# Performance work log

Measured on AMD Instinct MI355X. Metric: run time of the kernel, lower is better.

Reference implementation:

```python
"""Two layers of a conditioned hybrid decoder trunk (Hymba-style parallel head groups).

Each layer (macaron, pre-RMSNorm, adaLN shift/scale/gate from the conditioning vector c):
  h = h + 1/2 * gate1 * SwiGLU_1(mod1(RMSNorm(h)))
  h = h + gate2 * W_out[ SGU_heads(P) || DilatedAttn_heads(P) ],  P = mod2(RMSNorm(h)) @ W_in
  h = h + 1/2 * gate3 * SwiGLU_2(mod3(RMSNorm(h)))
followed by one final RMSNorm.

Mixer A: chunked causal spatial gating unit (gMLP): u * (tril(W_s) v + b) inside 128-position chunks, 4 heads of 128 channels.
Mixer B: causal LongNet mixture of dilated sliding-window attentions, 8 heads of 64 with rotary; each head runs the
(window, dilation) patterns (128,1), (512,4), (2048,16) on residue-class subsequences (keys gathered by stride) and the
branch outputs are combined weighted by their softmax denominators.

Inputs: x (BATCH, SEQ, D_MODEL), c (BATCH, D_MODEL), per-layer stacked weights. Output: (BATCH, SEQ, D_MODEL).
"""
import math
import jax, jax.numpy as jnp
from jax import lax

D_MODEL = 1024
BATCH = 8
SEQ = 4096
DEPTH = 2

MIX_WIDTH = D_MODEL
SGU_WIDTH = MIX_WIDTH // 2
SGU_HEADS = 4
SGU_HEAD_DIM = SGU_WIDTH // SGU_HEADS
CHUNK = 128
ATT_WIDTH = MIX_WIDTH - SGU_WIDTH
ATT_HEADS = 8
ATT_HEAD_DIM = ATT_WIDTH // ATT_HEADS
DILATED_PATTERNS = ((128, 1), (512, 4), (2048, 16))
ATT_BLOCK = 128
ROPE_THETA = 10000.0
D_FF = 2816
IN_WIDTH = 2 * SGU_WIDTH + 3 * ATT_WIDTH
N_ADA = 9
EPS = 1e-6


def rmsnorm(x, g):
    xf = x.astype(jnp.float32)
    y = xf * lax.rsqrt(jnp.mean(xf * xf, axis=-1, keepdims=True) + EPS)
    return (y * g.astype(jnp.float32)).astype(x.dtype)


def modulate(h, shift, scale):
    return h * (1.0 + scale[:, None, :]) + shift[:, None, :]


def swiglu(y, w_gate, w_up, w_down):
    return (jax.nn.silu(y @ w_gate) * (y @ w_up)) @ w_down


def rope_tables(S, dh, dtype):
    inv = ROPE_THETA ** (-jnp.arange(0, dh, 2, dtype=jnp.float32) / dh)
    ang = jnp.arange(S, dtype=jnp.float32)[:, None] * inv[None, :]
    ang = jnp.concatenate([ang, ang], axis=-1)
    return jnp.cos(ang)[:, None, :].astype(dtype), jnp.sin(ang)[:, None, :].astype(dtype)


def apply_rope(t, cos, sin):
    half = t.shape[-1] // 2
    rot = jnp.concatenate([-t[..., half:], t[..., :half]], axis=-1)
    return t * cos + rot * sin


def spatial_gating(u, v, ln_g, ln_b, w_s, b_s):
    """Chunked causal gMLP spatial gating. u, v: (B,S,H,dh); w_s: (H,CHUNK,CHUNK); b_s: (H,CHUNK)."""
    B, S, H, dh = u.shape
    u = jax.nn.gelu(u)
    v = jax.nn.gelu(v)
    vf = v.astype(jnp.float32)
    mu = jnp.mean(vf, axis=-1, keepdims=True)
    var = jnp.mean(jnp.square(vf - mu), axis=-1, keepdims=True)
    vn = ((vf - mu) * lax.rsqrt(var + EPS)).astype(v.dtype) * ln_g + ln_b
    vc = vn.reshape(B, S // CHUNK, CHUNK, H, dh)
    causal = jnp.tril(jnp.ones((CHUNK, CHUNK), dtype=bool))
    ws = jnp.where(causal[None], w_s, jnp.zeros_like(w_s))
    z = jnp.einsum('hij,bnjhc->bnihc', ws, vc) + b_s.T[None, None, :, :, None]
    return u * z.reshape(B, S, H, dh)


def dilated_branch(q, k, v, window, dil):
    """Causal dilated sliding-window attention: query t attends t - i*dil, i = 0..window//dil.
    q,k,v: (B,S,H,dh). Returns output (B,S,H,dh) f32 and log-sum-exp (B,S,H) f32."""
    B, S, H, dh = q.shape
    n_back = window // dil
    span = dil * ATT_BLOCK
    S_pad = -(-S // span) * span
    L = S_pad // dil
    nb = L // ATT_BLOCK

    def to_blocks(t):
        t = jnp.pad(t, ((0, 0), (0, S_pad - S), (0, 0), (0, 0)))
        t = t.reshape(B, L, dil, H, dh).transpose(0, 2, 3, 1, 4)
        return t.reshape(B, dil, H, nb, ATT_BLOCK, dh)

    def with_prev(t):
        prev = jnp.concatenate([jnp.zeros_like(t[:, :, :, :1]), t[:, :, :, :-1]], axis=3)
        return jnp.concatenate([prev, t], axis=4)

    qb = to_blocks(q)
    kk = with_prev(to_blocks(k))
    vv = with_prev(to_blocks(v))
    s = jnp.einsum('brhnqd,brhnkd->brhnqk', qb, kk,
                   preferred_element_type=jnp.float32) * (1.0 / math.sqrt(dh))
    qi = jnp.arange(ATT_BLOCK)[:, None]
    ki = jnp.arange(2 * ATT_BLOCK)[None, :]
    diff = qi + ATT_BLOCK - ki
    band = (diff >= 0) & (diff <= n_back)
    valid = (jnp.arange(nb)[:, None, None] > 0) | (ki[None] >= ATT_BLOCK)
    mask = band[None] & valid
    s = jnp.where(mask, s, -jnp.inf)
    m = jnp.max(s, axis=-1, keepdims=True)
    p = jnp.exp(s - m)
    den = jnp.sum(p, axis=-1, keepdims=True)
    o = jnp.einsum('brhnqk,brhnkd->brhnqd', p, vv.astype(jnp.float32)) / den
    lse = (m + jnp.log(den))[..., 0]
    o = o.reshape(B, dil, H, L, dh).transpose(0, 3, 1, 2, 4).reshape(B, S_pad, H, dh)[:, :S]
    lse = lse.reshape(B, dil, H, L).transpose(0, 3, 1, 2).reshape(B, S_pad, H)[:, :S]
    return o, lse


def dilated_mixture(q, k, v):
    outs, lses = [], []
    for window, dil in DILATED_PATTERNS:
        o, lse = dilated_branch(q, k, v, window, dil)
        outs.append(o)
        lses.append(lse)
    w = jax.nn.softmax(jnp.stack(lses, axis=0), axis=0)
    o = jnp.sum(w[..., None] * jnp.stack(outs, axis=0), axis=0)
    return o.astype(q.dtype)


def setup_inputs(seed: int = 0) -> dict:
    key = jax.random.key(seed)
    ks = jax.random.split(key, 20)
    f32 = jnp.float32
    nrm = lambda k, shape, scale: jax.random.normal(k, shape, f32) * scale
    return {
        "x": nrm(ks[0], (BATCH, SEQ, D_MODEL), 1.0),
        "c": nrm(ks[1], (BATCH, D_MODEL), 1.0),
        "ada_w": nrm(ks[2], (DEPTH, D_MODEL, N_ADA * D_MODEL), D_MODEL ** -0.5),
        "ada_b": nrm(ks[3], (DEPTH, N_ADA * D_MODEL), 0.02),
        "norm_g": 1.0 + nrm(ks[4], (DEPTH, 3, D_MODEL), 0.02),
        "ffn1_wg": nrm(ks[5], (DEPTH, D_MODEL, D_FF), D_MODEL ** -0.5),
        "ffn1_wu": nrm(ks[6], (DEPTH, D_MODEL, D_FF), D_MODEL ** -0.5),
        "ffn1_wd": nrm(ks[7], (DEPTH, D_FF, D_MODEL), D_FF ** -0.5),
        "ffn2_wg": nrm(ks[8], (DEPTH, D_MODEL, D_FF), D_MODEL ** -0.5),
        "ffn2_wu": nrm(ks[9], (DEPTH, D_MODEL, D_FF), D_MODEL ** -0.5),
        "ffn2_wd": nrm(ks[10], (DEPTH, D_FF, D_MODEL), D_FF ** -0.5),
        "w_in": nrm(ks[11], (DEPTH, D_MODEL, IN_WIDTH), D_MODEL ** -0.5),
        "sgu_ln_g": 1.0 + nrm(ks[12], (DEPTH, SGU_HEADS, SGU_HEAD_DIM), 0.02),
        "sgu_ln_b": nrm(ks[13], (DEPTH, SGU_HEADS, SGU_HEAD_DIM), 0.02),
        "sgu_w": nrm(ks[14], (DEPTH, SGU_HEADS, CHUNK, CHUNK), CHUNK ** -0.5),
        "sgu_b": 1.0 + nrm(ks[15], (DEPTH, SGU_HEADS, CHUNK), 0.02),
        "w_out": nrm(ks[16], (DEPTH, MIX_WIDTH, D_MODEL), MIX_WIDTH ** -0.5),
        "final_g": 1.0 + nrm(ks[17], (D_MODEL,), 0.02),
    }


def reference(x, c, ada_w, ada_b, norm_g, ffn1_wg, ffn1_wu, ffn1_wd, ffn2_wg, ffn2_wu, ffn2_wd,
              w_in, sgu_ln_g, sgu_ln_b, sgu_w, sgu_b, w_out, final_g):
    B, S, D = x.shape
    cos, sin = rope_tables(S, ATT_HEAD_DIM, x.dtype)
    c_act = jax.nn.silu(c)
    h = x
    for l in range(DEPTH):
        mod = c_act @ ada_w[l] + ada_b[l]
        sh1, sc1, g1, sh2, sc2, g2, sh3, sc3, g3 = jnp.split(mod, N_ADA, axis=-1)

        y = modulate(rmsnorm(h, norm_g[l, 0]), sh1, sc1)
        h = h + 0.5 * g1[:, None, :] * swiglu(y, ffn1_wg[l], ffn1_wu[l], ffn1_wd[l])

        y = modulate(rmsnorm(h, norm_g[l, 1]), sh2, sc2)
        proj = y @ w_in[l]
        u_a, v_a, q_b, k_b, v_b = jnp.split(
            proj, [SGU_WIDTH, 2 * SGU_WIDTH, 2 * SGU_WIDTH + ATT_WIDTH, 2 * SGU_WIDTH + 2 * ATT_WIDTH], axis=-1)
        u_a = u_a.reshape(B, S, SGU_HEADS, SGU_HEAD_DIM)
        v_a = v_a.reshape(B, S, SGU_HEADS, SGU_HEAD_DIM)
        out_a = spatial_gating(u_a, v_a, sgu_ln_g[l], sgu_ln_b[l], sgu_w[l], sgu_b[l])
        q_b = apply_rope(q_b.reshape(B, S, ATT_HEADS, ATT_HEAD_DIM), cos, sin)
        k_b = apply_rope(k_b.reshape(B, S, ATT_HEADS, ATT_HEAD_DIM), cos, sin)
        v_b = v_b.reshape(B, S, ATT_HEADS, ATT_HEAD_DIM)
        out_b = dilated_mixture(q_b, k_b, v_b)
        mixed = jnp.concatenate([out_a.reshape(B, S, SGU_WIDTH), out_b.reshape(B, S, ATT_WIDTH)], axis=-1)
        h = h + g2[:, None, :] * (mixed @ w_out[l])

        y = modulate(rmsnorm(h, norm_g[l, 2]), sh3, sc3)
        h = h + 0.5 * g3[:, None, :] * swiglu(y, ffn2_wg[l], ffn2_wu[l], ffn2_wd[l])
    return rmsnorm(h, final_g)
```

## Files before the change

### kernel.hip

```cpp
#include <hip/hip_runtime.h>
#include <hip/hip_cooperative_groups.h>
#include <cstdio>
namespace cg = cooperative_groups;

#define LAS __attribute__((address_space(3)))
#define DI __device__ __forceinline__
typedef unsigned short bf16_t;
typedef short bf16x8 __attribute__((ext_vector_type(8)));
typedef short s16x4 __attribute__((ext_vector_type(4)));
typedef float f32x4 __attribute__((ext_vector_type(4)));
typedef float f32x2 __attribute__((ext_vector_type(2)));
typedef float f32x16 __attribute__((ext_vector_type(16)));
typedef unsigned u32x4 __attribute__((ext_vector_type(4)));
typedef unsigned u32x2 __attribute__((ext_vector_type(2)));

constexpr int DM = 1024, NB = 8, SEQ = 4096, MTOK = NB * SEQ, FF = 2816, INW = 2560, NADA = 9;
constexpr int NTHR = 512;
constexpr float EPS = 1e-6f;

constexpr size_t SZ_UP = (size_t)2 * FF * DM * 2;
constexpr size_t SZ_DN = (size_t)DM * FF * 2;
constexpr size_t SZ_IN = (size_t)INW * DM * 2;
constexpr size_t SZ_OUT = (size_t)DM * DM * 2;
constexpr size_t WS_UP = 0;
// ... 9 lines not shown
constexpr size_t WS_H = WS_MIX + (size_t)MTOK * DM * 2;
constexpr size_t WS_BUP = WS_H + (size_t)MTOK * DM * 2;
constexpr size_t WS_BIN = WS_BUP + (size_t)4 * 8 * 2 * FF * 4;
constexpr size_t WS_BAR = WS_BIN + (size_t)2 * 8 * INW * 4;
constexpr size_t WS_SSQ = WS_BAR + 16384;
constexpr size_t ZERO_BYTES = 16384 + (size_t)7 * MTOK * 4;
constexpr size_t WS_END = WS_BAR + ZERO_BYTES;

struct Params {
    const float *x, *c, *ada_w, *ada_b, *norm_g, *f1g, *f1u, *f1d, *f2g, *f2u, *f2d, *w_in, *sgu_ln_g, *sgu_ln_b, *sgu_w, *sgu_b, *w_out, *final_g;
    float* out; unsigned char* ws;
};

DI int launder_v(int x) { asm volatile("" : "+v"(x)); return x; }
template <class T> DI T* launder_p(T* q) { size_t z = 0; asm volatile("" : "+s"(z)); return (T*)((unsigned char*)q + z); }
DI float bf2f(unsigned short v) { return __uint_as_float((unsigned)v << 16); }
DI unsigned short f2bf(float f) { unsigned u = __float_as_uint(f); u += 0x7fffu + ((u >> 16) & 1u); return (unsigned short)(u >> 16); }
DI unsigned cvt_pk_bf16(float lo, float hi) { unsigned r; asm("v_cvt_pk_bf16_f32 %0, %1, %2" : "=v"(r) : "v"(lo), "v"(hi)); return r; }
DI float fast_exp2(float x) { return __builtin_amdgcn_exp2f(x); }
DI float fast_rcp(float x) { return __builtin_amdgcn_rcpf(x); }
DI float silu_f(float x) { return x * fast_rcp(1.0f + fast_exp2(-1.4426950409f * x)); }
DI float gelu_tanh_f(float x) { const float t = 0.7978845608f * (x + 0.044715f * x * x * x); return x * fast_rcp(1.0f + fast_exp2(-2.8853900818f * t)); }

namespace pg8 {
constexpr int BM = 256, BK = 64, HALF = 128, HTB = HALF * BK * 2, STAGE_BYTES = 8 * HTB, NXCD = 8, WGM = 8;
DI int lds_byte(int r, int c) { const int st = (r >> 4) * 2 + (c >> 5), rr = r & 15, cc = c & 31, ob = rr * 64 + cc * 2; return st * 1024 + (ob ^ (((ob >> 9) & 1) << 5)); }
DI void stage_rc(int b, int& R, int& C) { const int st = b / 1024, sb = b % 1024, swz = sb ^ (((sb >> 9) & 1) << 5); R = (st >> 1) * 16 + swz / 64; C = (st & 1) * 32 + (swz % 64) / 2; }
DI int perm32(int rho) { const int n = rho >> 4, i = rho & 15; return 8 * (i >> 2) + 4 * n + (i & 3); }
struct Unit { int pm, pn; };
struct Gemm { const bf16_t* A; const bf16_t* Bt; int M, N, K; };
struct StaticOrder {
    int nM, nN, nwg, G, c;
    DI void init(int M, int N, int G_, int c_) { nM = M / BM; nN = N / BM; nwg = nM * nN; G = G_; c = c_; }
    DI bool next(int i, Unit& u) const {
        const long L = (long)i * G + c; if (L >= nwg) return false;
        int wgid = (int)L; { const int q = nwg / NXCD, r = nwg % NXCD, xcd = wgid % NXCD, off = wgid / NXCD; wgid = (xcd < r ? xcd * (q + 1) : r * (q + 1) + (xcd - r) * q) + off; }
        const int nig = WGM * nN, gid = wgid / nig, fm = gid * WGM, gsz = (nM - fm) < WGM ? (nM - fm) : WGM;
        u.pm = fm + ((wgid % nig) % gsz); u.pn = (wgid % nig) / gsz; return true;
    }
};

template <class Epi>
DI void gemm_phase(LAS unsigned char* lds, const Gemm g, const StaticOrder& S, const Epi& E) {
    const int tid = launder_v(threadIdx.x), wid = __builtin_amdgcn_readfirstlane(tid >> 6), lane = tid & 63, wr = wid >> 2, wc = wid & 3, fr = lane & 15, fq = lane >> 4;
    const int K = g.K, nt = K / BK;
    unsigned voffA[2], voffB[2];
#pragma unroll
    for (int i = 0; i < 2; ++i) { int R, C; stage_rc(tid * 16 + i * 8192, R, C); const int Rb = Epi::PERM ? ((R & ~31) + perm32(R & 31)) : R;
        voffA[i] = (unsigned)(R * K + C) * 2u; voffB[i] = (unsigned)(Rb * K + C) * 2u; }
    const size_t kstep = (size_t)(BK * 2);
    const size_t hstep = (size_t)HALF * K * 2;
    const size_t tstep = 2 * hstep;
    const unsigned ldsw = (unsigned)wid * 1024u;
    const int aoff = lds_byte(wr * 64 + fr, fq * 8), boff = lds_byte(wc * 32 + fr, fq * 8);
#define PG8_SA(b, h) (((b) * 2 + (h)) * HTB)
#define PG8_SB(b, h) ((4 + (b) * 2 + (h)) * HTB)
#define PG8_STAGE(bufoff, gbase, voff) do { _Pragma("unroll") for (int _i = 0; _i < 2; ++_i) \
        __builtin_amdgcn_global_load_lds((const unsigned*)((const char*)(gbase) + (voff)[_i]), (LAS unsigned*)(lds + (bufoff) + ldsw + _i * 8192), 16, 0, 0); } while (0)
#define PG8_LDA(dst, b, h) do { _Pragma("unroll") for (int m = 0; m < 4; ++m) _Pragma("unroll") for (int k = 0; k < 2; ++k) dst[m][k] = *(const LAS bf16x8*)(lds + PG8_SA(b, h) + aoff + m * 2048 + k * 1024); } while (0)
// ... 127 lines not shown
                const u32x4 q = hb[it];
                f32x4 h0 = {__uint_as_float(q.x << 16), __uint_as_float(q.x & 0xffff0000u), __uint_as_float(q.y << 16), __uint_as_float(q.y & 0xffff0000u)};
                f32x4 h1 = {__uint_as_float(q.z << 16), __uint_as_float(q.z & 0xffff0000u), __uint_as_float(q.w << 16), __uint_as_float(q.w & 0xffff0000u)};
                h0 += gv0 * acc[ai][bj][m][0]; h1 += gv1 * acc[ai][bj][m][1];
                rs[it] += h0[0] * h0[0] + h0[1] * h0[1] + h0[2] * h0[2] + h0[3] * h0[3] + h1[0] * h1[0] + h1[1] * h1[1] + h1[2] * h1[2] + h1[3] * h1[3];
                u32x4 wh; wh.x = cvt_pk_bf16(h0[0], h0[1]); wh.y = cvt_pk_bf16(h0[2], h0[3]); wh.z = cvt_pk_bf16(h1[0], h1[1]); wh.w = cvt_pk_bf16(h1[2], h1[3]);
                *(u32x4*)(hout + off) = wh;
                if (has_y) { const f32x4 a0 = h0 * gm0, a1 = h1 * gm1;
                    u32x4 wy; wy.x = cvt_pk_bf16(a0[0], a0[1]); wy.y = cvt_pk_bf16(a0[2], a0[3]); wy.z = cvt_pk_bf16(a1[0], a1[1]); wy.w = cvt_pk_bf16(a1[2], a1[3]);
                    *(u32x4*)(ynext + off) = wy; }
            }
            __builtin_amdgcn_sched_barrier(0);
        }
#pragma unroll
        for (int it = 0; it < 8; ++it) {
            float v = rs[it]; v += __shfl_xor(v, 16); v += __shfl_xor(v, 32);
            if (fq == 0) (void)__hip_atomic_fetch_add(ssqn + row0 + (it >> 2) * 128 + (it & 3) * 16, v, __ATOMIC_RELAXED, __HIP_MEMORY_SCOPE_AGENT);
        }
    }
};
struct EpiIn {
    static constexpr bool PERM = true;
    bf16_t* P; const float* rope; const float* ssq; const float* bias;
    DI void operator()(const f32x4 (&acc)[2][2][4][2], const pg8::Unit& u, int wr, int wc, int fr, int fq) const {
        const int row0 = u.pm * 256 + wr * 64 + fr, col0 = u.pn * 256 + wc * 32 + 8 * fq, kind = u.pn >> 1, b = (u.pm * 256) / SEQ;
        const int i0 = 16 * (wc & 1) + 4 * fq;
        const bool is_rope = (kind == 2 || kind == 3);
        const float* bp = bias + (size_t)b * INW + col0;
        const f32x4 bv00 = *(const f32x4*)bp, bv01 = *(const f32x4*)(bp + 4), bv10 = *(const f32x4*)(bp + 128), bv11 = *(const f32x4*)(bp + 132);
        float sq[8];
#pragma unroll
// ... 101 lines not shown
            const int r = it - IT_DN0, lf = r / T_DN, t = r % T_DN, nb = t / 44, kb = t % 44, l = lf >> 1, f = lf & 1;
            const float* src = (f ? p.f2d : p.f1d) + (size_t)l * FF * DM;
            tr_tile(src, DM, nb * 64, kb * 64, (bf16_t*)(ws + WS_DN + (size_t)lf * SZ_DN), FF, nb * 64, false, (LAS float*)lds, tid);
        } else if (it < IT_OUT0) {
            const int r = it - IT_IN0, l = r / T_IN, t = r % T_IN, nb = t >> 4, kb = t & 15, n0 = nb * 64;
            tr_tile(p.w_in + (size_t)l * DM * INW, INW, n0, kb * 64, (bf16_t*)(ws + WS_IN + (size_t)l * SZ_IN), DM, n0, (n0 >= 1024 && n0 < 2048), (LAS float*)lds, tid);
        } else {
            const int r = it - IT_OUT0, l = r / T_OUT, t = r % T_OUT, nb = t >> 4, kb = t & 15;
            tr_tile(p.w_out + (size_t)l * DM * DM, DM, nb * 64, kb * 64, (bf16_t*)(ws + WS_OUT + (size_t)l * SZ_OUT), DM, nb * 64, false, (LAS float*)lds, tid);
        }
    }
}

DI float wave_sum(float v) {
#pragma unroll
    for (int o = 32; o >= 1; o >>= 1) v += __shfl_xor(v, o);
    return v;
}
DI void norm0_phase(const float* h, const float* g, const float* sc, bf16_t* y, float* ssq, bf16_t* hb, int tid) {
    tid = launder_v(tid);
    const int wave = tid >> 6, lane = tid & 63;
    for (int row = blockIdx.x * 8 + wave; row < MTOK; row += gridDim.x * 8) {
        const int b = row / SEQ;
        const float* hp = h + (size_t)row * DM;
        f32x4 v[4]; float ss = 0.f;
#pragma unroll
        for (int i = 0; i < 4; ++i) { v[i] = *(const f32x4*)(hp + i * 256 + lane * 4); ss += v[i][0] * v[i][0] + v[i][1] * v[i][1] + v[i][2] * v[i][2] + v[i][3] * v[i][3]; }
        ss = wave_sum(ss);
        if (lane == 0) ssq[row] = ss;
#pragma unroll
        for (int i = 0; i < 4; ++i) {
// ... 63 lines not shown
    tid = launder_v(tid); unsigned char* wsl = launder_p(p.ws);
    const bf16_t* P = (const bf16_t*)(wsl + WS_PG); bf16_t* mixed = (bf16_t*)(wsl + WS_MIX);
    const int b = item >> 7, rem = item & 127, chunk = rem >> 2, hh = rem & 3;
    const size_t T0 = (size_t)b * SEQ + chunk * 128;
    {
        const int j = tid >> 2, qd = tid & 3;
        const bf16_t* vp = P + (T0 + j) * INW + 512 + 128 * hh + 32 * qd;
        float v[32];
#pragma unroll
        for (int i = 0; i < 4; ++i) { const u32x4 w = *(const u32x4*)(vp + 8 * i);
#pragma unroll
            for (int k = 0; k < 4; ++k) { v[8 * i + 2 * k] = __uint_as_float(w[k] << 16); v[8 * i + 2 * k + 1] = __uint_as_float(w[k] & 0xffff0000u); } }
        float sum = 0.f;
#pragma unroll
        for (int i = 0; i < 32; ++i) sum += v[i];
        sum += __shfl_xor(sum, 1); sum += __shfl_xor(sum, 2);
        const float mu = sum * (1.0f / 128.0f);
        float sq = 0.f;
#pragma unroll
        for (int i = 0; i < 32; ++i) { const float d = v[i] - mu; sq += d * d; }
        sq += __shfl_xor(sq, 1); sq += __shfl_xor(sq, 2);
        const float rstd = rsqrtf(sq * (1.0f / 128.0f) + EPS);
        const float* lg = p.sgu_ln_g + ((size_t)l * 4 + hh) * 128 + 32 * qd; const float* lb = p.sgu_ln_b + ((size_t)l * 4 + hh) * 128 + 32 * qd;
#pragma unroll
        for (int i = 0; i < 32; ++i) { const float o = (v[i] - mu) * rstd * lg[i] + lb[i]; *(LAS bf16_t*)(lds + (32 * qd + i) * 272 + j * 2) = f2bf(o); }
    }
    __syncthreads();
    {
        const int wave = __builtin_amdgcn_readfirstlane(tid >> 6), lane = tid & 63, r = lane & 31, h = lane >> 5;
        const int c0 = 32 * (wave & 3);
        const bf16_t* Wsb = (const bf16_t*)(wsl + WS_SGUW) + ((size_t)l * 4 + hh) * 128 * 128;
#pragma unroll
        for (int q = 0; q < 2; ++q) {
            const int itile = (wave < 4) ? (q ? 3 : 0) : (q ? 2 : 1), i0 = 32 * itile;
            f32x16 acc;
#pragma unroll
// ... 15 lines not shown
                acc = MFMA32(af, wf[ks], acc);
            }
#pragma unroll
            for (int g = 0; g < 4; ++g) {
                const int c = c0 + 8 * g + 4 * h;
                const u32x2 uw = uwv[g];
                const float u0 = __uint_as_float(uw.x << 16), u1 = __uint_as_float(uw.x & 0xffff0000u), u2 = __uint_as_float(uw.y << 16), u3 = __uint_as_float(uw.y & 0xffff0000u);
                u32x2 w; w.x = cvt_pk_bf16(u0 * (acc[4 * g] + bs), u1 * (acc[4 * g + 1] + bs)); w.y = cvt_pk_bf16(u2 * (acc[4 * g + 2] + bs), u3 * (acc[4 * g + 3] + bs));
                *(u32x2*)(mixed + tok * DM + 128 * hh + c) = w;
            }
        }
    }
    __syncthreads();
}

constexpr int AT_OPITCH = 136, AT_LSE_OFF = 512 * AT_OPITCH, AT_V_OFF = AT_LSE_OFF + 2048, AT_VPITCH = 144, AT_VBYTES = 32 * AT_VPITCH;
DI void attn_item(const Params& p, int item, LAS unsigned char* lds, int tid) {
    tid = launder_v(tid); unsigned char* wsl = launder_p(p.ws);
    const bf16_t* P = (const bf16_t*)(wsl + WS_PG); bf16_t* mixed = (bf16_t*)(wsl + WS_MIX);
    const int wave = __builtin_amdgcn_readfirstlane(tid >> 6), lane = tid & 63, r = lane & 31, h = lane >> 5;
    const int xcd = item & 7, li = item >> 3, bh = (li >> 3) * 8 + xcd, sp = li & 7, b = bh >> 3, hd = bh & 7;
    const bf16_t* Pb = P + (size_t)b * SEQ * INW;
    LAS unsigned char* Ost = lds; LAS float* Lse = (LAS float*)(lds + AT_LSE_OFF); LAS unsigned char* Vst = lds + AT_V_OFF + wave * AT_VBYTES;
    const int vkey = lane >> 1, vhalf = lane & 1;
    const int trq = (lane >> 2) & 3, trp = lane & 3, dhalf = (lane >> 4) & 1;
    const LAS unsigned char* trbase = Vst + (4 * h + trq) * AT_VPITCH + 32 * dhalf + 8 * trp;
    for (int br = 0; br < 3; ++br) {
        const int ldil = 2 * br, dil = 1 << ldil;
        for (int tk = wave; tk < 16; tk += 8) {
            const int res = tk & (dil - 1), qtl = tk >> ldil;
            const int Pq0 = ((sp * 512) >> ldil) + 32 * qtl;
            bf16x8 qf[4];
            { const bf16_t* qp = Pb + (size_t)(res + dil * (Pq0 + r)) * INW + 1024 + 64 * hd + 32 * h;
#pragma unroll
              for (int s = 0; s < 4; ++s) qf[s] = *(const bf16x8*)(qp + 8 * s); }
            f32x16 o0, o1;
#pragma unroll
            for (int i = 0; i < 16; ++i) { o0[i] = 0.f; o1[i] = 0.f; }
            float m = -INFINITY, lsum = 0.f;
            const int jmin = (Pq0 >= 128) ? 0 : 4 - (Pq0 >> 5);
            bf16x8 kf[3][4]; u32x4 vr[3][4];
#define AT_LOAD(j, bi) do { const int _jj = ((j) < jmin) ? jmin : (j); const int _P0 = Pq0 + 32 * (_jj - 4); \
                const bf16_t* _kp = Pb + (size_t)(res + dil * (_P0 + r)) * INW + 1536 + 64 * hd + 32 * h; \
                const bf16_t* _vp = Pb + (size_t)(res + dil * (_P0 + vkey)) * INW + 2048 + 64 * hd + 32 * vhalf; \
                _Pragma("unroll") for (int _s = 0; _s < 4; ++_s) { kf[bi][_s] = *(const bf16x8*)(_kp + 8 * _s); vr[bi][_s] = *(const u32x4*)(_vp + 8 * _s); } } while (0)
            AT_LOAD(0, 0); AT_LOAD(1, 1); AT_LOAD(2, 2);
#pragma unroll
            for (int j = 0; j < 5; ++j) {
                const int bi = j % 3;
                if (j >= jmin) {
                    f32x16 sc;
#pragma unroll
                    for (int i = 0; i < 16; ++i) sc[i] = 0.f;
#pragma unroll
                    for (int s = 0; s < 4; ++s) sc = MFMA32(kf[bi][s], qf[s], sc);
                    if (j == 0) {
#pragma unroll
                        for (int i = 0; i < 16; ++i) { const int kk = 8 * (i >> 2) + 4 * h + (i & 3); if (kk < r) sc[i] = -INFINITY; }
                    }
                    if (j == 4) {
#pragma unroll
                        for (int i = 0; i < 16; ++i) { const int kk = 8 * (i >> 2) + 4 * h + (i & 3); if (kk > r) sc[i] = -INFINITY; }
                    }
                    float tmax = sc[0];
#pragma unroll
                    for (int i = 1; i < 16; ++i) tmax = fmaxf(tmax, sc[i]);
                    tmax = fmaxf(tmax, __shfl_xor(tmax, 32));
                    const float mnew = fmaxf(m, tmax), alpha = fast_exp2(m - mnew);
                    m = mnew;
                    float psum = 0.f;
#pragma unroll
                    for (int i = 0; i < 16; ++i) { sc[i] = fast_exp2(sc[i] - mnew); psum += sc[i]; }
                    lsum = lsum * alpha + psum;
#pragma unroll
                    for (int i = 0; i < 16; ++i) { o0[i] *= alpha; o1[i] *= alpha; }
#pragma unroll
                    for (int s = 0; s < 4; ++s) *(LAS u32x4*)(Vst + vkey * AT_VPITCH + 64 * vhalf + 16 * s) = vr[bi][s];
                    asm volatile("" ::: "memory");
                    const bf16x8 pb0 = pack8(sc, 0), pb1 = pack8(sc, 1);
#pragma unroll
                    for (int s2 = 0; s2 < 2; ++s2) {
#pragma unroll
                        for (int dt = 0; dt < 2; ++dt) {
                            const s16x4 lo = __builtin_amdgcn_ds_read_tr16_b64_v4i16((LAS s16x4*)(trbase + (16 * s2) * AT_VPITCH + 64 * dt));
                            const s16x4 hi = __builtin_amdgcn_ds_read_tr16_b64_v4i16((LAS s16x4*)(trbase + (16 * s2 + 8) * AT_VPITCH + 64 * dt));
                            const bf16x8 vf = __builtin_shufflevector(lo, hi, 0, 1, 2, 3, 4, 5, 6, 7);
                            if (dt == 0) o0 = MFMA32(vf, s2 ? pb1 : pb0, o0); else o1 = MFMA32(vf, s2 ? pb1 : pb0, o1);
                        }
                    }
                    asm volatile("" ::: "memory");
                }
                if (j + 3 < 5) AT_LOAD(j + 3, bi);
            }
#undef AT_LOAD
            const float ltot = lsum + __shfl_xor(lsum, 32);
            float lse = m + __builtin_amdgcn_logf(ltot);
            float fn = fast_rcp(ltot), fp = 0.f;
            const int tl = res + dil * (32 * qtl + r);
            LAS unsigned char* orow = Ost + tl * AT_OPITCH + 8 * h;
            if (br > 0) {
                const float lp = Lse[tl], mx = fmaxf(lp, lse), wp = fast_exp2(lp - mx), wn = fast_exp2(lse - mx), den = wp + wn, iden = fast_rcp(den);
                fp = wp * iden; fn = fn * wn * iden; lse = mx + __builtin_amdgcn_logf(den);
            }
            if (br < 2) { if (h == 0) Lse[tl] = lse; }
            bf16_t* grow = mixed + ((size_t)b * SEQ + sp * 512 + tl) * DM + 512 + 64 * hd + 4 * h;
#pragma unroll
            for (int dt = 0; dt < 2; ++dt)
#pragma unroll
                for (int g = 0; g < 4; ++g) {
                    float v0 = (dt ? o1 : o0)[4 * g] * fn, v1 = (dt ? o1 : o0)[4 * g + 1] * fn, v2 = (dt ? o1 : o0)[4 * g + 2] * fn, v3 = (dt ? o1 : o0)[4 * g + 3] * fn;
                    if (br > 0) { const u32x2 pw = *(const LAS u32x2*)(orow + 64 * dt + 16 * g);
                        v0 += fp * __uint_as_float(pw.x << 16); v1 += fp * __uint_as_float(pw.x & 0xffff0000u); v2 += fp * __uint_as_float(pw.y << 16); v3 += fp * __uint_as_float(pw.y & 0xffff0000u); }
                    u32x2 w; w.x = cvt_pk_bf16(v0, v1); w.y = cvt_pk_bf16(v2, v3);
                    if (br < 2) *(LAS u32x2*)(orow + 64 * dt + 16 * g) = w; else *(u32x2*)(grow + 32 * dt + 8 * g) = w;
                }
        }
        __syncthreads();
    }
}


#define XB_TMO      128
#define XB_XCNT(j)  (256  + 64 * (j))
#define XB_XSUB(j)  (1280 + 64 * (j))
#define XB_XGEN(j)  (2304 + 64 * (j))
#define XB_TOP      3328
#define XB_TOPGEN   3392
#define XCD_BAR_WORDS 3456
#define XB_SPIN_CAP (1u << 20)
DI unsigned xb_ld(unsigned* p)              { return __hip_atomic_load(p, __ATOMIC_RELAXED, __HIP_MEMORY_SCOPE_AGENT); }
DI unsigned xb_add(unsigned* p, unsigned v) { return __hip_atomic_fetch_add(p, v, __ATOMIC_RELAXED, __HIP_MEMORY_SCOPE_AGENT); }
DI unsigned xb_xcc_id() { return (unsigned)__builtin_amdgcn_s_getreg((3 << 11) | 20) & 0xFu; }
#define XB_SPIN(cond, bar) do { unsigned _sp = 0; while (cond) { __builtin_amdgcn_s_sleep(1); \
// ... 5 lines not shown
    return b;
}
DI void xcd_barrier_complete(unsigned* bar, unsigned x, unsigned& nloc, unsigned& nx) {
    const unsigned G = gridDim.x * gridDim.y * gridDim.z;
    unsigned sum, cnt, mine, sp = 0u;
    for (;;) {
        sum = 0u; cnt = 0u; mine = 0u;
#pragma unroll
        for (unsigned j = 0; j < 16; ++j) { const unsigned c = xb_ld(&bar[XB_XCNT(j)]); sum += c; cnt += (c > 0u) ? 1u : 0u; mine = (j == x) ? c : mine; }
        if (sum == G) break;
        __builtin_amdgcn_s_sleep(1);
        if ((++sp & 255u) == 0u) { if (xb_ld(&bar[XB_TMO])) break; if (sp > XB_SPIN_CAP) { atomicAdd(&bar[XB_TMO], 1u); break; } }
    }
    nloc = mine > 0u ? mine : 1u; nx = cnt > 0u ? cnt : 1u;
}
DI void xcd_barrier(const XcdBarrier& b0) {
    asm volatile("s_waitcnt vmcnt(0)" ::: "memory");
    __syncthreads();
    if (threadIdx.x == 0) {
        XcdBarrier b; b.bar = launder_p(b0.bar); b.x = xb_xcc_id(); b.st = b0.st;
        unsigned* bar = b.bar;
        __builtin_amdgcn_s_waitcnt(0);
        unsigned nloc = b.st[0], nx = b.st[1];
        if (nloc == 0u) { xcd_barrier_complete(bar, b.x, nloc, nx); b.st[0] = nloc; b.st[1] = nx; }
        const unsigned old = xb_add(&bar[XB_XSUB(b.x)], 1u);
        const unsigned gen = old / nloc;
        if (old + 1u == (gen + 1u) * nloc) {
            __builtin_amdgcn_fence(__ATOMIC_RELEASE, "agent");
            asm volatile("s_waitcnt vmcnt(0)" ::: "memory");
            const unsigned og = xb_add(&bar[XB_TOP], 1u);
            const unsigned tg = og / nx;
            if (og + 1u == (tg + 1u) * nx) xb_add(&bar[XB_TOPGEN], 1u);
            else XB_SPIN(xb_ld(&bar[XB_TOPGEN]) == tg, bar);
            __builtin_amdgcn_fence(__ATOMIC_ACQUIRE, "agent");
            xb_add(&bar[XB_XGEN(b.x)], 1u);
            asm volatile("s_waitcnt vmcnt(0)" ::: "memory");
        } else {
            XB_SPIN(xb_ld(&bar[XB_XGEN(b.x)]) == gen, bar);
            __builtin_amdgcn_fence(__ATOMIC_ACQUIRE, "agent");
            asm volatile("s_waitcnt vmcnt(0)" ::: "memory");
        }
    }
    __syncthreads();
}

__global__ void __launch_bounds__(NTHR, 2) fwd_megakernel(Params p) {
    extern __shared__ __attribute__((aligned(16))) unsigned char smem[];
    LAS unsigned char* lds = (LAS unsigned char*)smem;
    cg::grid_group grid = cg::this_grid();
    const int tid = threadIdx.x;
    unsigned char* ws = p.ws;
    volatile LAS unsigned* bst = (volatile LAS unsigned*)(lds + 131072);
    if (tid < 4) bst[tid] = 0u;
    __syncthreads();
    const XcdBarrier xbar = xcd_barrier_post((unsigned*)(ws + WS_BAR), bst);

    prelude_phase(p, lds, tid);
    if (gridDim.x == 0x7fffffffu) grid.sync();
    xcd_barrier(xbar);
    norm0_phase(p.x, p.norm_g, (const float*)(ws + WS_MOD) + DM, (bf16_t*)(ws + WS_Y), (float*)(ws + WS_SSQ), (bf16_t*)(ws + WS_H), tid);
    bias_phase(ws, tid);
    xcd_barrier(xbar);

    for (int l = 0; l < 2; ++l) {
        for (int sb = 0; sb < 3; ++sb) {
            ws = launder_p(ws);
            const float* mod = (const float*)(ws + WS_MOD);
            const float* modl = mod + (size_t)l * 8 * (NADA * DM);
            bf16_t* Y = (bf16_t*)(ws + WS_Y); bf16_t* PG = (bf16_t*)(ws + WS_PG);
            const int slot = l * 3 + sb;
            float* ssq = (float*)(ws + WS_SSQ);
            bf16_t* H = (bf16_t*)(ws + WS_H);
            const bf16_t* A2; const bf16_t* B2; int K2; float gsc;
            if (sb != 1) {
                const int lf = l * 2 + (sb >> 1);
                pg8::Gemm g{Y, (const bf16_t*)(ws + WS_UP + (size_t)lf * SZ_UP), MTOK, 2 * FF, DM};
                pg8::StaticOrder S; S.init(MTOK, 2 * FF, (int)gridDim.x, (int)blockIdx.x);
                EpiSwiglu E{PG, ssq + (size_t)slot * MTOK, (const float*)(ws + WS_BUP) + (size_t)lf * 8 * (2 * FF)};
                pg8::gemm_phase<EpiSwiglu>(lds, g, S, E);
                xcd_barrier(xbar);
                A2 = PG; B2 = (const bf16_t*)(ws + WS_DN + (size_t)lf * SZ_DN); K2 = FF; gsc = 0.5f;
            } else {
                pg8::Gemm g{Y, (const bf16_t*)(ws + WS_IN + (size_t)l * SZ_IN), MTOK, INW, DM};
                pg8::StaticOrder S; S.init(MTOK, INW, (int)gridDim.x, (int)blockIdx.x);
                EpiIn E{PG, (const float*)(ws + WS_ROPE), ssq + (size_t)slot * MTOK, (const float*)(ws + WS_BIN) + (size_t)l * 8 * INW};
                pg8::gemm_phase<EpiIn>(lds, g, S, E);
                xcd_barrier(xbar);
                for (int it = blockIdx.x; it < 1024; it += gridDim.x) sgu_item(p, l, it, lds, tid);
                for (int it = blockIdx.x; it < 512; it += gridDim.x) attn_item(p, it, lds, tid);
                xcd_barrier(xbar);
                A2 = (const bf16_t*)(ws + WS_MIX); B2 = (const bf16_t*)(ws + WS_OUT + (size_t)l * SZ_OUT); K2 = DM; gsc = 1.0f;
            }
            {
                const int ns = slot + 1, nl = ns / 3, nsb = ns % 3;
                pg8::Gemm g{A2, B2, MTOK, DM, K2};
                pg8::StaticOrder S; S.init(MTOK, DM, (int)gridDim.x, (int)blockIdx.x);
                EpiResid E{H, H, modl + (3 * sb + 2) * DM, (ns < 6) ? Y : (bf16_t*)nullptr, ssq + (size_t)ns * MTOK,
                           p.norm_g + (size_t)(ns < 6 ? ns : 0) * DM, mod + (size_t)(ns < 6 ? nl : 0) * 8 * (NADA * DM) + (3 * nsb + 1) * DM, gsc, 0.f};
                pg8::gemm_phase<EpiResid>(lds, g, S, E);
                xcd_barrier(xbar);
            }
        }
    }
    ws = launder_p(ws);
    final_norm_phase((const bf16_t*)(ws + WS_H), p.out, p.final_g, (const float*)(ws + WS_SSQ) + (size_t)6 * MTOK, tid);
}

constexpr int LDS_BYTES = 131072 + 16;
extern "C" void kernel_launch(void* const* d_in, const int* in_sizes, int n_in, void* d_out, int out_size, void* d_ws, size_t ws_size, hipStream_t stream) {
    static int grid_blocks = 0;
    if (!grid_blocks) {
        int dev = 0, cus = 0, per_cu = 0;
        hipGetDevice(&dev);
        hipDeviceGetAttribute(&cus, hipDeviceAttributeMultiprocessorCount, dev);
        hipFuncSetAttribute((const void*)fwd_megakernel, hipFuncAttributeMaxDynamicSharedMemorySize, LDS_BYTES);
        hipOccupancyMaxActiveBlocksPerMultiprocessor(&per_cu, (const void*)fwd_megakernel, NTHR, LDS_BYTES);
        if (per_cu < 1) per_cu = 1;
        grid_blocks = cus * per_cu;
        if (ws_size < WS_END) fprintf(stderr, "kernel_launch: workspace too small (%zu < %zu)\n", ws_size, (size_t)WS_END);
    }
    Params p{};
    p.x = (const float*)d_in[0]; p.c = (const float*)d_in[1]; p.ada_w = (const float*)d_in[2]; p.ada_b = (const float*)d_in[3]; p.norm_g = (const float*)d_in[4];
    p.f1g = (const float*)d_in[5]; p.f1u = (const float*)d_in[6]; p.f1d = (const float*)d_in[7]; p.f2g = (const float*)d_in[8]; p.f2u = (const float*)d_in[9]; p.f2d = (const float*)d_in[10];
// ... 9 lines not shown
```

Measured before the change: 3.292 ms.

## Restage attention K/V through swizzled LDS with cross-tile prefetch and rematerialized thread ids

The dilated attention item now loads Q, K and V with coalesced 16-byte row-chunk loads and writes them into a per-wave swizzled LDS image. Fragments are read back from that image, with V read through transposing LDS reads. The six (branch, tile) tasks are flattened into one loop so the next task's Q/K/V loads are issued during the current task's last blocks, and the workgroup sync now happens every two tasks instead of after every branch. Thread and lane ids are recomputed from a scalar wave id plus mbcnt, and shuffles go through ds_bpermute, to cut long-lived vector registers across the megakernel. The cost is extra LDS traffic and more LDS, since the barrier slot moves above the new per-wave 8 KB buffers.

Result: faster. 3.206 ms, median of 2 (-2.6%).

```diff
diff --git a/kernel.hip b/kernel.hip
--- a/kernel.hip
+++ b/kernel.hip
@@ -47,6 +47,9 @@
 
 DI int launder_v(int x) { asm volatile("" : "+v"(x)); return x; }
 template <class T> DI T* launder_p(T* q) { size_t z = 0; asm volatile("" : "+s"(z)); return (T*)((unsigned char*)q + z); }
+DI int fresh_lane() { unsigned z = 0; asm volatile("" : "+s"(z)); return (int)__builtin_amdgcn_mbcnt_hi(~0u, __builtin_amdgcn_mbcnt_lo(~0u, z)); }
+DI int fresh_tid(int wave_s) { asm volatile("" : "+s"(wave_s)); return wave_s * 64 + fresh_lane(); }
+DI float xshfl(float v, int mask) { const int idx = (fresh_lane() ^ mask) << 2; return __int_as_float(__builtin_amdgcn_ds_bpermute(idx, __float_as_int(v))); }
 DI float bf2f(unsigned short v) { return __uint_as_float((unsigned)v << 16); }
 DI unsigned short f2bf(float f) { unsigned u = __float_as_uint(f); u += 0x7fffu + ((u >> 16) & 1u); return (unsigned short)(u >> 16); }
 DI unsigned cvt_pk_bf16(float lo, float hi) { unsigned r; asm("v_cvt_pk_bf16_f32 %0, %1, %2" : "=v"(r) : "v"(lo), "v"(hi)); return r; }
@@ -74,8 +77,8 @@
 };
 
 template <class Epi>
-DI void gemm_phase(LAS unsigned char* lds, const Gemm g, const StaticOrder& S, const Epi& E) {
-    const int tid = launder_v(threadIdx.x), wid = __builtin_amdgcn_readfirstlane(tid >> 6), lane = tid & 63, wr = wid >> 2, wc = wid & 3, fr = lane & 15, fq = lane >> 4;
+DI void gemm_phase(LAS unsigned char* lds, const Gemm g, const StaticOrder& S, const Epi& E, int tid_in) {
+    const int tid = launder_v(tid_in), wid = __builtin_amdgcn_readfirstlane(tid >> 6), lane = tid & 63, wr = wid >> 2, wc = wid & 3, fr = lane & 15, fq = lane >> 4;
     const int K = g.K, nt = K / BK;
     unsigned voffA[2], voffB[2];
 #pragma unroll
@@ -233,7 +236,7 @@
         }
 #pragma unroll
         for (int it = 0; it < 8; ++it) {
-            float v = rs[it]; v += __shfl_xor(v, 16); v += __shfl_xor(v, 32);
+            float v = rs[it]; v += xshfl(v, 16); v += xshfl(v, 32);
             if (fq == 0) (void)__hip_atomic_fetch_add(ssqn + row0 + (it >> 2) * 128 + (it & 3) * 16, v, __ATOMIC_RELAXED, __HIP_MEMORY_SCOPE_AGENT);
         }
     }
@@ -365,7 +368,7 @@
 
 DI float wave_sum(float v) {
 #pragma unroll
-    for (int o = 32; o >= 1; o >>= 1) v += __shfl_xor(v, o);
+    for (int o = 32; o >= 1; o >>= 1) v += xshfl(v, o);
     return v;
 }
 DI void norm0_phase(const float* h, const float* g, const float* sc, bf16_t* y, float* ssq, bf16_t* hb, int tid) {
@@ -459,12 +462,12 @@
         float sum = 0.f;
 #pragma unroll
         for (int i = 0; i < 32; ++i) sum += v[i];
-        sum += __shfl_xor(sum, 1); sum += __shfl_xor(sum, 2);
+        sum += xshfl(sum, 1); sum += xshfl(sum, 2);
         const float mu = sum * (1.0f / 128.0f);
         float sq = 0.f;
 #pragma unroll
         for (int i = 0; i < 32; ++i) { const float d = v[i] - mu; sq += d * d; }
-        sq += __shfl_xor(sq, 1); sq += __shfl_xor(sq, 2);
+        sq += xshfl(sq, 1); sq += xshfl(sq, 2);
         const float rstd = rsqrtf(sq * (1.0f / 128.0f) + EPS);
         const float* lg = p.sgu_ln_g + ((size_t)l * 4 + hh) * 128 + 32 * qd; const float* lb = p.sgu_ln_b + ((size_t)l * 4 + hh) * 128 + 32 * qd;
 #pragma unroll
@@ -510,46 +513,67 @@
     __syncthreads();
 }
 
-constexpr int AT_OPITCH = 136, AT_LSE_OFF = 512 * AT_OPITCH, AT_V_OFF = AT_LSE_OFF + 2048, AT_VPITCH = 144, AT_VBYTES = 32 * AT_VPITCH;
+constexpr int AT_OPITCH = 136, AT_LSE_OFF = 512 * AT_OPITCH, AT_V_OFF = AT_LSE_OFF + 2048, AT_WBYTES = 8192;
+constexpr int LDS_BARW = AT_V_OFF + 8 * AT_WBYTES;
 DI void attn_item(const Params& p, int item, LAS unsigned char* lds, int tid) {
     tid = launder_v(tid); unsigned char* wsl = launder_p(p.ws);
     const bf16_t* P = (const bf16_t*)(wsl + WS_PG); bf16_t* mixed = (bf16_t*)(wsl + WS_MIX);
     const int wave = __builtin_amdgcn_readfirstlane(tid >> 6), lane = tid & 63, r = lane & 31, h = lane >> 5;
     const int xcd = item & 7, li = item >> 3, bh = (li >> 3) * 8 + xcd, sp = li & 7, b = bh >> 3, hd = bh & 7;
     const bf16_t* Pb = P + (size_t)b * SEQ * INW;
-    LAS unsigned char* Ost = lds; LAS float* Lse = (LAS float*)(lds + AT_LSE_OFF); LAS unsigned char* Vst = lds + AT_V_OFF + wave * AT_VBYTES;
-    const int vkey = lane >> 1, vhalf = lane & 1;
+    LAS unsigned char* Ost = lds; LAS float* Lse = (LAS float*)(lds + AT_LSE_OFF);
+    LAS unsigned char* Kimg = lds + AT_V_OFF + wave * AT_WBYTES; LAS unsigned char* Vimg = Kimg + 4096;
+    const int lrow = lane >> 3, lch = lane & 7;
+    int wo[4];
+#pragma unroll
+    for (int s = 0; s < 4; ++s) wo[s] = (8 * s + lrow) * 128 + 16 * (lch ^ ((((lrow >> 1) & 1) << 2) | ((2 * s + (lrow >> 2)) & 3)));
+    const int kro = 128 * r + 64 * (h ^ ((r >> 1) & 1)), krx = (r >> 2) & 3;
     const int trq = (lane >> 2) & 3, trp = lane & 3, dhalf = (lane >> 4) & 1;
-    const LAS unsigned char* trbase = Vst + (4 * h + trq) * AT_VPITCH + 32 * dhalf + 8 * trp;
-    for (int br = 0; br < 3; ++br) {
-        const int ldil = 2 * br, dil = 1 << ldil;
-        for (int tk = wave; tk < 16; tk += 8) {
-            const int res = tk & (dil - 1), qtl = tk >> ldil;
-            const int Pq0 = ((sp * 512) >> ldil) + 32 * qtl;
-            bf16x8 qf[4];
-            { const bf16_t* qp = Pb + (size_t)(res + dil * (Pq0 + r)) * INW + 1024 + 64 * hd + 32 * h;
-#pragma unroll
-              for (int s = 0; s < 4; ++s) qf[s] = *(const bf16x8*)(qp + 8 * s); }
+    int trb[2][2];
+#pragma unroll
+    for (int sec = 0; sec < 2; ++sec)
+#pragma unroll
+        for (int dt = 0; dt < 2; ++dt)
+            trb[sec][dt] = 128 * (8 * sec + 4 * h + trq) + 16 * ((4 * dt + 2 * dhalf + (trp >> 1)) ^ ((((trq >> 1) & 1) << 2) | ((2 * sec + h) & 3))) + 8 * (trp & 1);
+    bf16x8 qf[4]; u32x4 qn[4]; u32x4 kf[3][4]; u32x4 vr[3][4];
+#define AT_DESC(t, ldil_, dil_, res_, qtl_, Pq0_, jmin_) const int ldil_ = 2 * ((t) >> 1), dil_ = 1 << ldil_, _tk##res_ = wave + 8 * ((t) & 1), res_ = _tk##res_ & (dil_ - 1), qtl_ = _tk##res_ >> ldil_, \
+        Pq0_ = ((sp * 512) >> ldil_) + 32 * qtl_, jmin_ = (Pq0_ >= 128) ? 0 : 4 - (Pq0_ >> 5)
+#define AT_LOADX(res_, dil_, Pq0_, jmin_, j, bi) do { const int _jj = ((j) < jmin_) ? jmin_ : (j); const int _P0 = Pq0_ + 32 * (_jj - 4); \
+        const bf16_t* _kp = Pb + (size_t)(res_ + dil_ * (_P0 + lrow)) * INW + 1536 + 64 * hd + 8 * lch; \
+        _Pragma("unroll") for (int _s = 0; _s < 4; ++_s) { kf[bi][_s] = *(const u32x4*)(_kp + (size_t)(8 * _s * dil_) * INW); vr[bi][_s] = *(const u32x4*)(_kp + (size_t)(8 * _s * dil_) * INW + 512); } } while (0)
+#define AT_LOADQ(dst, res_, dil_, Pq0_) do { const bf16_t* _qp = Pb + (size_t)(res_ + dil_ * (Pq0_ + lrow)) * INW + 1024 + 64 * hd + 8 * lch; \
+        _Pragma("unroll") for (int _s = 0; _s < 4; ++_s) dst[_s] = *(const u32x4*)(_qp + (size_t)(8 * _s * dil_) * INW); } while (0)
+#define AT_QFRAGS() do { asm volatile("" ::: "memory"); _Pragma("unroll") for (int _s = 0; _s < 4; ++_s) *(LAS u32x4*)(Kimg + wo[_s]) = qn[_s]; asm volatile("" ::: "memory"); \
+        _Pragma("unroll") for (int _s = 0; _s < 4; ++_s) qf[_s] = *(const LAS bf16x8*)(Kimg + kro + 16 * (_s ^ krx)); asm volatile("" ::: "memory"); } while (0)
+    { AT_DESC(0, l0, d0, r0, q0, P0_, j0); (void)l0; (void)q0;
+      AT_LOADQ(qn, r0, d0, P0_); AT_LOADX(r0, d0, P0_, j0, 0, 0); AT_LOADX(r0, d0, P0_, j0, 1, 1); AT_LOADX(r0, d0, P0_, j0, 2, 2); }
+    for (int t = 0; t < 6; ++t) {
+        {
+            const int br = t >> 1;
+            AT_DESC(t, ldil, dil, res, qtl, Pq0, jmin);
+            const int tn = (t < 5) ? t + 1 : 5;
+            AT_DESC(tn, ldiln, diln, resn, qtln, Pq0n, jminn); (void)ldiln; (void)qtln;
+            AT_QFRAGS();
             f32x16 o0, o1;
 #pragma unroll
             for (int i = 0; i < 16; ++i) { o0[i] = 0.f; o1[i] = 0.f; }
             float m = -INFINITY, lsum = 0.f;
-            const int jmin = (Pq0 >= 128) ? 0 : 4 - (Pq0 >> 5);
-            bf16x8 kf[3][4]; u32x4 vr[3][4];
-#define AT_LOAD(j, bi) do { const int _jj = ((j) < jmin) ? jmin : (j); const int _P0 = Pq0 + 32 * (_jj - 4); \
-                const bf16_t* _kp = Pb + (size_t)(res + dil * (_P0 + r)) * INW + 1536 + 64 * hd + 32 * h; \
-                const bf16_t* _vp = Pb + (size_t)(res + dil * (_P0 + vkey)) * INW + 2048 + 64 * hd + 32 * vhalf; \
-                _Pragma("unroll") for (int _s = 0; _s < 4; ++_s) { kf[bi][_s] = *(const bf16x8*)(_kp + 8 * _s); vr[bi][_s] = *(const u32x4*)(_vp + 8 * _s); } } while (0)
-            AT_LOAD(0, 0); AT_LOAD(1, 1); AT_LOAD(2, 2);
 #pragma unroll
             for (int j = 0; j < 5; ++j) {
                 const int bi = j % 3;
                 if (j >= jmin) {
+                    asm volatile("" ::: "memory");
+#pragma unroll
+                    for (int s = 0; s < 4; ++s) { *(LAS u32x4*)(Kimg + wo[s]) = kf[bi][s]; *(LAS u32x4*)(Vimg + wo[s]) = vr[bi][s]; }
+                    asm volatile("" ::: "memory");
+                    bf16x8 kfr[4];
+#pragma unroll
+                    for (int s = 0; s < 4; ++s) kfr[s] = *(const LAS bf16x8*)(Kimg + kro + 16 * (s ^ krx));
                     f32x16 sc;
 #pragma unroll
                     for (int i = 0; i < 16; ++i) sc[i] = 0.f;
 #pragma unroll
-                    for (int s = 0; s < 4; ++s) sc = MFMA32(kf[bi][s], qf[s], sc);
+                    for (int s = 0; s < 4; ++s) sc = MFMA32(kfr[s], qf[s], sc);
                     if (j == 0) {
 #pragma unroll
                         for (int i = 0; i < 16; ++i) { const int kk = 8 * (i >> 2) + 4 * h + (i & 3); if (kk < r) sc[i] = -INFINITY; }
@@ -561,7 +585,7 @@
                     float tmax = sc[0];
 #pragma unroll
                     for (int i = 1; i < 16; ++i) tmax = fmaxf(tmax, sc[i]);
-                    tmax = fmaxf(tmax, __shfl_xor(tmax, 32));
+                    tmax = fmaxf(tmax, xshfl(tmax, 32));
                     const float mnew = fmaxf(m, tmax), alpha = fast_exp2(m - mnew);
                     m = mnew;
                     float psum = 0.f;
@@ -570,26 +594,23 @@
                     lsum = lsum * alpha + psum;
 #pragma unroll
                     for (int i = 0; i < 16; ++i) { o0[i] *= alpha; o1[i] *= alpha; }
-#pragma unroll
-                    for (int s = 0; s < 4; ++s) *(LAS u32x4*)(Vst + vkey * AT_VPITCH + 64 * vhalf + 16 * s) = vr[bi][s];
-                    asm volatile("" ::: "memory");
                     const bf16x8 pb0 = pack8(sc, 0), pb1 = pack8(sc, 1);
 #pragma unroll
                     for (int s2 = 0; s2 < 2; ++s2) {
 #pragma unroll
                         for (int dt = 0; dt < 2; ++dt) {
-                            const s16x4 lo = __builtin_amdgcn_ds_read_tr16_b64_v4i16((LAS s16x4*)(trbase + (16 * s2) * AT_VPITCH + 64 * dt));
-                            const s16x4 hi = __builtin_amdgcn_ds_read_tr16_b64_v4i16((LAS s16x4*)(trbase + (16 * s2 + 8) * AT_VPITCH + 64 * dt));
+                            const s16x4 lo = __builtin_amdgcn_ds_read_tr16_b64_v4i16((LAS s16x4*)(Vimg + trb[0][dt] + 2048 * s2));
+                            const s16x4 hi = __builtin_amdgcn_ds_read_tr16_b64_v4i16((LAS s16x4*)(Vimg + trb[1][dt] + 2048 * s2));
                             const bf16x8 vf = __builtin_shufflevector(lo, hi, 0, 1, 2, 3, 4, 5, 6, 7);
                             if (dt == 0) o0 = MFMA32(vf, s2 ? pb1 : pb0, o0); else o1 = MFMA32(vf, s2 ? pb1 : pb0, o1);
                         }
                     }
                     asm volatile("" ::: "memory");
                 }
-                if (j + 3 < 5) AT_LOAD(j + 3, bi);
-            }
-#undef AT_LOAD
-            const float ltot = lsum + __shfl_xor(lsum, 32);
+                if (j + 3 < 5) AT_LOADX(res, dil, Pq0, jmin, j + 3, bi);
+                else { if (j == 2) AT_LOADQ(qn, resn, diln, Pq0n); AT_LOADX(resn, diln, Pq0n, jminn, bi, bi); }
+            }
+            const float ltot = lsum + xshfl(lsum, 32);
             float lse = m + __builtin_amdgcn_logf(ltot);
             float fn = fast_rcp(ltot), fp = 0.f;
             const int tl = res + dil * (32 * qtl + r);
@@ -611,8 +632,12 @@
                     if (br < 2) *(LAS u32x2*)(orow + 64 * dt + 16 * g) = w; else *(u32x2*)(grow + 32 * dt + 8 * g) = w;
                 }
         }
-        __syncthreads();
-    }
+        if (t & 1) __syncthreads();
+    }
+#undef AT_DESC
+#undef AT_LOADX
+#undef AT_LOADQ
+#undef AT_QFRAGS
 }
 
 
@@ -648,10 +673,10 @@
     }
     nloc = mine > 0u ? mine : 1u; nx = cnt > 0u ? cnt : 1u;
 }
-DI void xcd_barrier(const XcdBarrier& b0) {
+DI void xcd_barrier(const XcdBarrier& b0, int tid) {
     asm volatile("s_waitcnt vmcnt(0)" ::: "memory");
     __syncthreads();
-    if (threadIdx.x == 0) {
+    if (tid == 0) {
         XcdBarrier b; b.bar = launder_p(b0.bar); b.x = xb_xcc_id(); b.st = b0.st;
         unsigned* bar = b.bar;
         __builtin_amdgcn_s_waitcnt(0);
@@ -682,19 +707,21 @@
     extern __shared__ __attribute__((aligned(16))) unsigned char smem[];
     LAS unsigned char* lds = (LAS unsigned char*)smem;
     cg::grid_group grid = cg::this_grid();
-    const int tid = threadIdx.x;
+    const int tid0 = threadIdx.x;
+    const int wave_s = __builtin_amdgcn_readfirstlane(tid0 >> 6);
+#define TID() fresh_tid(wave_s)
     unsigned char* ws = p.ws;
-    volatile LAS unsigned* bst = (volatile LAS unsigned*)(lds + 131072);
-    if (tid < 4) bst[tid] = 0u;
+    volatile LAS unsigned* bst = (volatile LAS unsigned*)(lds + LDS_BARW);
+    if (tid0 < 4) bst[tid0] = 0u;
     __syncthreads();
     const XcdBarrier xbar = xcd_barrier_post((unsigned*)(ws + WS_BAR), bst);
 
-    prelude_phase(p, lds, tid);
+    prelude_phase(p, lds, tid0);
     if (gridDim.x == 0x7fffffffu) grid.sync();
-    xcd_barrier(xbar);
-    norm0_phase(p.x, p.norm_g, (const float*)(ws + WS_MOD) + DM, (bf16_t*)(ws + WS_Y), (float*)(ws + WS_SSQ), (bf16_t*)(ws + WS_H), tid);
-    bias_phase(ws, tid);
-    xcd_barrier(xbar);
+    xcd_barrier(xbar, TID());
+    norm0_phase(p.x, p.norm_g, (const float*)(ws + WS_MOD) + DM, (bf16_t*)(ws + WS_Y), (float*)(ws + WS_SSQ), (bf16_t*)(ws + WS_H), TID());
+    bias_phase(ws, TID());
+    xcd_barrier(xbar, TID());
 
     for (int l = 0; l < 2; ++l) {
         for (int sb = 0; sb < 3; ++sb) {
@@ -711,18 +738,18 @@
                 pg8::Gemm g{Y, (const bf16_t*)(ws + WS_UP + (size_t)lf * SZ_UP), MTOK, 2 * FF, DM};
                 pg8::StaticOrder S; S.init(MTOK, 2 * FF, (int)gridDim.x, (int)blockIdx.x);
                 EpiSwiglu E{PG, ssq + (size_t)slot * MTOK, (const float*)(ws + WS_BUP) + (size_t)lf * 8 * (2 * FF)};
-                pg8::gemm_phase<EpiSwiglu>(lds, g, S, E);
-                xcd_barrier(xbar);
+                pg8::gemm_phase<EpiSwiglu>(lds, g, S, E, TID());
+                xcd_barrier(xbar, TID());
                 A2 = PG; B2 = (const bf16_t*)(ws + WS_DN + (size_t)lf * SZ_DN); K2 = FF; gsc = 0.5f;
             } else {
                 pg8::Gemm g{Y, (const bf16_t*)(ws + WS_IN + (size_t)l * SZ_IN), MTOK, INW, DM};
                 pg8::StaticOrder S; S.init(MTOK, INW, (int)gridDim.x, (int)blockIdx.x);
                 EpiIn E{PG, (const float*)(ws + WS_ROPE), ssq + (size_t)slot * MTOK, (const float*)(ws + WS_BIN) + (size_t)l * 8 * INW};
-                pg8::gemm_phase<EpiIn>(lds, g, S, E);
-                xcd_barrier(xbar);
-                for (int it = blockIdx.x; it < 1024; it += gridDim.x) sgu_item(p, l, it, lds, tid);
-                for (int it = blockIdx.x; it < 512; it += gridDim.x) attn_item(p, it, lds, tid);
-                xcd_barrier(xbar);
+                pg8::gemm_phase<EpiIn>(lds, g, S, E, TID());
+                xcd_barrier(xbar, TID());
+                for (int it = blockIdx.x; it < 1024; it += gridDim.x) sgu_item(p, l, it, lds, TID());
+                for (int it = blockIdx.x; it < 512; it += gridDim.x) attn_item(p, it, lds, TID());
+                xcd_barrier(xbar, TID());
                 A2 = (const bf16_t*)(ws + WS_MIX); B2 = (const bf16_t*)(ws + WS_OUT + (size_t)l * SZ_OUT); K2 = DM; gsc = 1.0f;
             }
             {
@@ -731,16 +758,17 @@
                 pg8::StaticOrder S; S.init(MTOK, DM, (int)gridDim.x, (int)blockIdx.x);
                 EpiResid E{H, H, modl + (3 * sb + 2) * DM, (ns < 6) ? Y : (bf16_t*)nullptr, ssq + (size_t)ns * MTOK,
                            p.norm_g + (size_t)(ns < 6 ? ns : 0) * DM, mod + (size_t)(ns < 6 ? nl : 0) * 8 * (NADA * DM) + (3 * nsb + 1) * DM, gsc, 0.f};
-                pg8::gemm_phase<EpiResid>(lds, g, S, E);
-                xcd_barrier(xbar);
+                pg8::gemm_phase<EpiResid>(lds, g, S, E, TID());
+                xcd_barrier(xbar, TID());
             }
         }
     }
     ws = launder_p(ws);
-    final_norm_phase((const bf16_t*)(ws + WS_H), p.out, p.final_g, (const float*)(ws + WS_SSQ) + (size_t)6 * MTOK, tid);
-}
-
-constexpr int LDS_BYTES = 131072 + 16;
+    final_norm_phase((const bf16_t*)(ws + WS_H), p.out, p.final_g, (const float*)(ws + WS_SSQ) + (size_t)6 * MTOK, TID());
+}
+
+constexpr int LDS_BYTES = LDS_BARW + 16;
+static_assert(LDS_BARW >= 131072 && LDS_BYTES <= 160 * 1024, "LDS map");
 extern "C" void kernel_launch(void* const* d_in, const int* in_sizes, int n_in, void* d_out, int out_size, void* d_ws, size_t ws_size, hipStream_t stream) {
     static int grid_blocks = 0;
     if (!grid_blocks) {
```
